# Kernel optimization log

Measured on AMD Instinct MI355X. Metric: run time of the kernel, lower is better.

Reference implementation:

```python
import math
import jax
import jax.numpy as jnp
from jax import lax

D_MODEL = 1024
BATCH = 4
SEQ = 4096
DEPTH = 4

GRID_W = 64
CTX_LEN = 256
N_MOD = 9
MACARON = 0.5
ALPHA = (2 * DEPTH) ** 0.25
BETA = (8 * DEPTH) ** -0.25
LN_EPS = 1e-5
RMS_EPS = 1e-6
F_TINY = 1e-20
FFN_HIDDEN = 2816

HG_DK = 128
HG_DV = 128
HG_HEADS = (D_MODEL // 2) // HG_DV
HG_K = HG_HEADS * HG_DK
HG_V = HG_HEADS * HG_DV
HG_CHUNK = 64
POOL_WINDOWS = (2, 4, 8, 16)
POOL_GROUPS = 4
POOL_WIDTH = D_MODEL // 2
POOL_GC = POOL_WIDTH // POOL_GROUPS
EVEN_SIZES = (HG_K, HG_V, HG_V, HG_K, HG_K, POOL_WIDTH)
EVEN_IN = sum(EVEN_SIZES)
EVEN_SPLITS = tuple(sum(EVEN_SIZES[:i + 1]) for i in range(len(EVEN_SIZES) - 1))
EVEN_MIX = HG_V + POOL_WIDTH

DA_HD = 64
DA_VD = 2 * DA_HD
DA_HEADS = D_MODEL // DA_VD
DA_QK = DA_HEADS * 2 * DA_HD
ODD_IN = 2 * DA_QK + DA_HEADS * DA_VD
ODD_MIX = DA_HEADS * DA_VD
Q_BLOCK = 128
ROPE_BASE = 10000.0
ROPE_AXIS = DA_HD // 2

N_EVEN = (DEPTH + 1) // 2
N_ODD = DEPTH // 2


def layer_norm(x, g, b):
    xf = x.astype(jnp.float32)
    mu = jnp.mean(xf, axis=-1, keepdims=True)
    xc = xf - mu
    var = jnp.mean(xc * xc, axis=-1, keepdims=True)
    y = xc * lax.rsqrt(var + LN_EPS) * g.astype(jnp.float32) + b.astype(jnp.float32)
    return y.astype(x.dtype)


def rms_norm(x, w):
    xf = x.astype(jnp.float32)
    y = xf * lax.rsqrt(jnp.mean(xf * xf, axis=-1, keepdims=True) + RMS_EPS)
    return (y * w.astype(jnp.float32)).astype(x.dtype)


def modulate(x, shift, scale):
    return x * (1.0 + scale) + shift


def swiglu(h, w_in, w_out):
    a, b = jnp.split(h @ w_in, 2, axis=-1)
    return (jax.nn.silu(a) * b) @ w_out


def ffn_substep(x, mods, w_in, w_out, g, b):
    shift, scale, gate = mods
    y = swiglu(modulate(x, shift, scale), w_in, w_out)
    return layer_norm(ALPHA * x + MACARON * gate * y, g, b)


def to_heads(a, hd):
    bsz, n, _ = a.shape
    return a.reshape(bsz, n, -1, hd).transpose(0, 2, 1, 3)


def from_heads(a):
    bsz, nh, n, hd = a.shape
    return a.transpose(0, 2, 1, 3).reshape(bsz, n, nh * hd)


def gla_chunk_scan(q, k, v, log_f, s0):
    bsz, nh, t, _ = q.shape
    dv = v.shape[-1]
    n = t // HG_CHUNK

    def to_chunks(a):
        return jnp.moveaxis(a.reshape(bsz, nh, n, HG_CHUNK, a.shape[-1]), 2, 0)

    causal = jnp.tril(jnp.ones((HG_CHUNK, HG_CHUNK), dtype=bool))

    def step(s, inp):
        qi, ki, vi, gi = inp
        b = jnp.cumsum(gi.astype(jnp.float32), axis=-2)
        diff = b[..., :, None, :] - b[..., None, :, :]
        decay = jnp.where(causal[:, :, None], jnp.exp(jnp.minimum(diff, 0.0)), 0.0)
        scores = jnp.einsum('bhtd,bhsd,bhtsd->bhts', qi, ki, decay)
        o = (jnp.einsum('bhts,bhsv->bhtv', scores, vi)
             + jnp.einsum('bhtd,bhdv->bhtv', qi * jnp.exp(b), s))
        b_last = b[..., -1:, :]
        s_new = (jnp.exp(b_last[..., 0, :])[..., None] * s
                 + jnp.einsum('bhsd,bhsv->bhdv', ki * jnp.exp(b_last - b), vi))
        return s_new, o

    s_fin, o = lax.scan(step, s0, (to_chunks(q), to_chunks(k), to_chunks(v), to_chunks(log_f)))
    o = jnp.moveaxis(o, 0, 2).reshape(bsz, nh, t, dv)
    return o, s_fin


def hgrn2_gates(f_raw, lb):
    z = to_heads(f_raw, HG_DK).astype(jnp.float32)
    lbh = lb.reshape(HG_HEADS, 1, HG_DK)
    f = lbh + (1.0 - lbh) * jax.nn.sigmoid(z)
    log_f = jnp.log(jnp.maximum(f, F_TINY))
    return log_f, 1.0 - f


def hgrn2_bidir(q_c, i_c, f_c, q_l, i_l, f_l, lb):
    flip = lambda a: jnp.flip(a, axis=2)
    bsz = q_c.shape[0]
    zero = jnp.zeros((bsz, HG_HEADS, HG_DK, HG_DV), jnp.float32)
    lf, k = hgrn2_gates(f_c[0], lb[0])
    o_cf, s_cf = gla_chunk_scan(q_c, k, i_c, lf, zero)
    lf, k = hgrn2_gates(f_l[0], lb[0])
    o_lf, _ = gla_chunk_scan(q_l, k, i_l, lf, s_cf)
    lf, k = hgrn2_gates(f_c[1], lb[1])
    o_cb, s_cb = gla_chunk_scan(flip(q_c), flip(k), flip(i_c), flip(lf), zero)
    lf, k = hgrn2_gates(f_l[1], lb[1])
    o_lb, _ = gla_chunk_scan(flip(q_l), flip(k), flip(i_l), flip(lf), s_cb)
    return o_cf + flip(o_cb), o_lf + flip(o_lb)


def multiscale_pool(u, pool_w, pool_scale):
    bsz, n, _ = u.shape
    uf = u.astype(jnp.float32)
    csum = jnp.concatenate([jnp.zeros((bsz, 1, POOL_WIDTH), jnp.float32), jnp.cumsum(uf, axis=1)], axis=1)
    pos = jnp.arange(n)
    groups = []
    for gi, w in enumerate(POOL_WINDOWS):
        lo = jnp.clip(pos - w // 2, 0, n)
        hi = jnp.clip(pos + (w - w // 2), 0, n)
        sl = slice(gi * POOL_GC, (gi + 1) * POOL_GC)
        win_sum = csum[:, hi, sl] - csum[:, lo, sl]
        count = (hi - lo).astype(jnp.float32)[None, :, None]
        groups.append(win_sum / count - uf[:, :, sl])
    pooled = jnp.stack(groups, axis=2)
    y = jnp.einsum('bngc,gcd->bngd', pooled, pool_w.astype(jnp.float32)).reshape(bsz, n, POOL_WIDTH)
    return (y * pool_scale.astype(jnp.float32)).astype(u.dtype)


def hgrn2_pool_mixer(h_lat, h_ctx, w_in, w_out, lb, norm_w, pool_w, pool_scale, need_ctx):
    def split(h):
        q, i, g, f_fw, f_bw, u = jnp.split(h @ w_in, EVEN_SPLITS, axis=-1)
        return to_heads(q, HG_DK) * HG_DK ** -0.5, to_heads(i, HG_DV), g, (f_fw, f_bw), u

    q_l, i_l, g_l, f_l, u_l = split(h_lat)
    q_c, i_c, g_c, f_c, u_c = split(h_ctx)
    o_c, o_l = hgrn2_bidir(q_c, i_c, f_c, q_l, i_l, f_l, lb)

    def readout(o, g, u):
        rec = from_heads(rms_norm(o, norm_w)).astype(u.dtype) * jax.nn.silu(g)
        return jnp.concatenate([rec, multiscale_pool(u, pool_w, pool_scale)], axis=-1) @ w_out

    y_lat = readout(o_l, g_l, u_l)
    y_ctx = readout(o_c, g_c, u_c) if need_ctx else None
    return y_lat, y_ctx


def axial_rope_tables(t):
    rows = t // GRID_W
    row = jnp.repeat(jnp.arange(rows, dtype=jnp.float32), GRID_W)
    col = jnp.tile(jnp.arange(GRID_W, dtype=jnp.float32), rows)
    inv_freq = ROPE_BASE ** (-jnp.arange(0, ROPE_AXIS, 2, dtype=jnp.float32) / ROPE_AXIS)
    ang_r = row[:, None] * inv_freq
    ang_c = col[:, None] * inv_freq
    ang = jnp.concatenate([ang_r, ang_r, ang_c, ang_c], axis=-1)
    return jnp.cos(ang), jnp.sin(ang)


def rotate_half(a):
    a1, a2 = jnp.split(a, 2, axis=-1)
    return jnp.concatenate([-a2, a1], axis=-1)


def apply_axial_rope(a, cos, sin):
    a_r, a_c = jnp.split(a, 2, axis=-1)
    return a * cos + jnp.concatenate([rotate_half(a_r), rotate_half(a_c)], axis=-1) * sin


def lambda_init(layer):
    return 0.8 - 0.6 * math.exp(-0.3 * layer)


def diff_attention_mixer(h_lat, h_ctx, w_in, w_out, lam_vec, sub_w, lam_init, need_ctx):
    bsz, t, _ = h_lat.shape

    def project(h):
        n = h.shape[1]
        q, k, v = jnp.split(h @ w_in, (DA_QK, 2 * DA_QK), axis=-1)
        q = q.reshape(bsz, n, DA_HEADS, 2, DA_HD).transpose(0, 2, 3, 1, 4) * DA_HD ** -0.5
        k = k.reshape(bsz, n, DA_HEADS, 2, DA_HD).transpose(0, 2, 3, 1, 4)
        return q, k, to_heads(v, DA_VD)

    q_l, k_l, v_l = project(h_lat)
    q_c, k_c, v_c = project(h_ctx)
    cos, sin = axial_rope_tables(t)
    q_l = apply_axial_rope(q_l, cos, sin).astype(h_lat.dtype)
    k_l = apply_axial_rope(k_l, cos, sin).astype(h_lat.dtype)
    lv = lam_vec.astype(jnp.float32)
    lam = jnp.exp(jnp.sum(lv[0] * lv[1])) - jnp.exp(jnp.sum(lv[2] * lv[3])) + lam_init

    def diff_attend(q, k, v):
        s = jnp.einsum('bhmqd,bhmkd->bhmqk', q, k).astype(jnp.float32)
        p = jax.nn.softmax(s, axis=-1)
        w = p[:, :, 0] - lam * p[:, :, 1]
        return jnp.einsum('bhqk,bhkv->bhqv', w.astype(v.dtype), v)

    k_all = jnp.concatenate([k_c, k_l], axis=3)
    v_all = jnp.concatenate([v_c, v_l], axis=2)
    n_blk = t // Q_BLOCK
    q_blocks = jnp.moveaxis(q_l.reshape(bsz, DA_HEADS, 2, n_blk, Q_BLOCK, DA_HD), 3, 0)
    o_l = lax.map(lambda qb: diff_attend(qb, k_all, v_all), q_blocks)
    o_l = jnp.moveaxis(o_l, 0, 2).reshape(bsz, DA_HEADS, t, DA_VD)

    def readout(o):
        return from_heads(rms_norm(o, sub_w) * (1.0 - lam_init)) @ w_out

    y_lat = readout(o_l)
    y_ctx = readout(diff_attend(q_c, k_c, v_c)) if need_ctx else None
    return y_lat, y_ctx


def setup_inputs(seed: int = 0) -> dict:
    key = jax.random.key(seed)
    ks = jax.random.split(key, 20)
    D = D_MODEL

    def nrm(k, shape, s):
        return jax.random.normal(k, shape, jnp.float32) * s

    return {
        'x': nrm(ks[0], (BATCH, SEQ, D), 1.0),
        'c': nrm(ks[1], (BATCH, D), 1.0),
        'ctx': nrm(ks[2], (BATCH, CTX_LEN, D), 1.0),
        'c_ctx': nrm(ks[3], (D,), 1.0),
        'w_ada': nrm(ks[4], (DEPTH, D, N_MOD * D), 0.5 * D ** -0.5),
        'b_ada': nrm(ks[5], (DEPTH, N_MOD * D), 0.02),
        'ln_g': 1.0 + nrm(ks[6], (DEPTH, 3, D), 0.02),
        'ln_b': nrm(ks[7], (DEPTH, 3, D), 0.02),
        'w_ffn_in': nrm(ks[8], (DEPTH, 2, D, 2 * FFN_HIDDEN), D ** -0.5),
        'w_ffn_out': nrm(ks[9], (DEPTH, 2, FFN_HIDDEN, D), BETA * FFN_HIDDEN ** -0.5),
        'w_in_even': nrm(ks[10], (N_EVEN, D, EVEN_IN), D ** -0.5),
        'w_out_even': nrm(ks[11], (N_EVEN, EVEN_MIX, D), BETA * EVEN_MIX ** -0.5),
        'hg_lb': nrm(ks[12], (N_EVEN, 2, HG_K), 0.5),
        'hg_norm_w': 1.0 + nrm(ks[13], (N_EVEN, HG_DV), 0.02),
        'pool_w': nrm(ks[14], (N_EVEN, POOL_GROUPS, POOL_GC, POOL_GC), POOL_GC ** -0.5),
        'pool_scale': 1.0 + nrm(ks[15], (N_EVEN, POOL_WIDTH), 0.1),
        'w_in_odd': nrm(ks[16], (N_ODD, D, ODD_IN), D ** -0.5),
        'w_out_odd': nrm(ks[17], (N_ODD, ODD_MIX, D), BETA * ODD_MIX ** -0.5),
        'da_lambda': nrm(ks[18], (N_ODD, 4, DA_HD), 0.1),
        'da_sub_w': 1.0 + nrm(ks[19], (N_ODD, DA_VD), 0.02),
    }


def reference(x, c, ctx, c_ctx, w_ada, b_ada, ln_g, ln_b, w_ffn_in, w_ffn_out,
              w_in_even, w_out_even, hg_lb, hg_norm_w, pool_w, pool_scale,
              w_in_odd, w_out_odd, da_lambda, da_sub_w):
    lb_soft = jax.nn.softmax(hg_lb.astype(jnp.float32), axis=0)
    lb_all = jnp.cumsum(lb_soft, axis=0) - lb_soft[0]
    c_act = jax.nn.silu(c)
# ... rest of the reference not shown
```

## Files before the change

kernel.hip:

```cpp
#include <hip/hip_runtime.h>
#include <hip/hip_cooperative_groups.h>
#include <cstdio>
namespace cg = cooperative_groups;

typedef __attribute__((ext_vector_type(8))) short bf16x8;
typedef __attribute__((ext_vector_type(4))) float f32x4;
typedef unsigned short u16;

#ifndef MULTI_LAUNCH
#define MULTI_LAUNCH 0
#endif

constexpr int D = 1024, NB = 4, SEQ = 4096, CTX = 256, FH = 2816;
constexpr int ML = NB * SEQ, MC = NB * CTX, MT = ML + MC;
constexpr int TK = CTX + SEQ;
constexpr int NCH = TK / 64;
constexpr float ALPHA = 1.6817928305074290f;
constexpr float LOG2E = 1.4426950408889634f;

constexpr size_t al256(size_t x) { return (x + 255) & ~(size_t)255; }
constexpr size_t OFF_WFI = 0;
constexpr size_t OFF_WFO = OFF_WFI + al256((size_t)4 * 2 * 5632 * 1024 * 2);
constexpr size_t OFF_WMI = OFF_WFO + al256((size_t)4 * 2 * 1024 * 2816 * 2);
constexpr size_t OFF_WMO = OFF_WMI + al256((size_t)4 * 3072 * 1024 * 2);
constexpr size_t OFF_WPL = OFF_WMO + al256((size_t)4 * 1024 * 1024 * 2);
constexpr size_t OFF_MODS = OFF_WPL + al256((size_t)2 * 4 * 128 * 128 * 2);
constexpr size_t OFF_LB = OFF_MODS + al256((size_t)4 * 5 * 9216 * 4);
constexpr size_t OFF_LAM = OFF_LB + al256((size_t)2 * 2 * 512 * 4);
constexpr size_t OFF_ROPE = OFF_LAM + 256;
constexpr size_t OFF_DEC = OFF_ROPE + al256((size_t)64 * 16 * 2 * 4);
constexpr size_t OFF_X = OFF_DEC + al256((size_t)32 * NCH * 128 * 4);
constexpr size_t OFF_H = OFF_X + al256((size_t)MT * 1024 * 4);
constexpr size_t OFF_PROJ = OFF_H + al256((size_t)MT * 1024 * 2);
constexpr size_t OFF_VT = OFF_PROJ + al256((size_t)MT * 3072 * 2);
constexpr size_t OFF_MIX = OFF_VT + al256((size_t)NB * 8 * 128 * TK * 2);
constexpr size_t OFF_POOLED = OFF_MIX + al256((size_t)MT * 1024 * 2);
constexpr size_t OFF_HID = OFF_POOLED + al256((size_t)MT * 512 * 2);
constexpr size_t OFF_Y = OFF_HID + al256((size_t)MT * FH * 2);
constexpr size_t OFF_END = OFF_Y + al256((size_t)MT * 1024 * 4);
constexpr size_t OFF_BAR = OFF_END;
constexpr size_t OFF_END2 = OFF_BAR + al256((size_t)3456 * 4);
constexpr size_t OFF_U = OFF_HID;
static_assert((size_t)32 * NCH * 16384 * 4 <= OFF_END - OFF_HID, "U alias too big");

struct P {
  const float *x, *c, *ctx, *c_ctx, *w_ada, *b_ada, *ln_g, *ln_b, *w_ffn_in, *w_ffn_out, *w_in_even, *w_out_even,
      *hg_lb, *hg_norm_w, *pool_w, *pool_scale, *w_in_odd, *w_out_odd, *da_lambda, *da_sub_w;
  float* out;
  char* ws;
};

typedef __attribute__((ext_vector_type(2))) __bf16 bf16v2;
typedef __attribute__((ext_vector_type(2))) float f32v2;
__device__ __forceinline__ unsigned pk2(float a, float b) {
  f32v2 v = {a, b};
  bf16v2 r = __builtin_convertvector(v, bf16v2);
  return *(unsigned*)&r;
}
__device__ __forceinline__ u16 f2bf(float f) { return (u16)(pk2(f, 0.f) & 0xffffu); }
__device__ __forceinline__ float bf2f(u16 h) { return __uint_as_float(((unsigned)h) << 16); }
__device__ __forceinline__ float sigm(float z) { return 1.f / (1.f + __expf(-z)); }
__device__ __forceinline__ float silu(float z) { return z / (1.f + __expf(-z)); }
__device__ __forceinline__ float ex2(float x) { return __builtin_amdgcn_exp2f(x); }
__device__ __forceinline__ void glds16(const void* g, void* l) {
  __builtin_amdgcn_global_load_lds((const unsigned*)g, (unsigned*)l, 16, 0, 0);
}
__device__ __forceinline__ int get_tid() { int t = threadIdx.x; asm volatile("" : "+v"(t)); return t; }
__device__ __forceinline__ int swz128(int row, int ch) { return row * 128 + ((ch ^ ((row >> 1) & 7)) << 4); }
__device__ __forceinline__ int swz256(int row, int ch) { return row * 256 + ((ch ^ (row & 15)) << 4); }
__device__ __forceinline__ f32x4 mfma16(bf16x8 a, bf16x8 b, f32x4 c) {
  return __builtin_amdgcn_mfma_f32_16x16x32_bf16(a, b, c, 0, 0, 0);
}
__device__ __forceinline__ float xor_sum(float v, int m) { return v + __shfl_xor(v, m, 64); }
__device__ __forceinline__ float xor_max(float v, int m) { return fmaxf(v, __shfl_xor(v, m, 64)); }
__device__ __forceinline__ void row_bpos(int row, int& b, int& pos) {
  if (row < ML) { b = row >> 12; pos = CTX + (row & 4095); }
  else { int r = row - ML; b = r >> 8; pos = r & 255; }
}
__device__ __forceinline__ int mod_row(int row) { return row < ML ? (row >> 12) : 4; }

constexpr int BM = 128, BN = 128, BK = 64;

template <class Epi>
__device__ __forceinline__ void gemm_tile(const u16* __restrict__ A, int lda, const u16* __restrict__ Bt, int ldb, int K,
                                          int m0, int n0, char* smem, const Epi& epi) {
  const int tid = get_tid(), lane = tid & 63, wid = tid >> 6, wr = wid >> 1, wc = wid & 1, fr = lane & 15, fq = lane >> 4;
  f32x4 acc[4][4];
#pragma unroll
  for (int m = 0; m < 4; ++m)
#pragma unroll
    for (int n = 0; n < 4; ++n) acc[m][n] = f32x4{0.f, 0.f, 0.f, 0.f};
  const int nk = K / BK;
  const u16* ga[4];
  const u16* gb[4];
#pragma unroll
  for (int i = 0; i < 4; ++i) {
    int q = tid + i * 256, row = q >> 3, ch = (q & 7) ^ ((row >> 1) & 7);
    ga[i] = A + (size_t)(m0 + row) * lda + ch * 8;
    gb[i] = Bt + (size_t)(n0 + row) * ldb + ch * 8;
  }
  __syncthreads();
#pragma unroll
  for (int i = 0; i < 4; ++i) {
    glds16(ga[i], smem + (tid + i * 256) * 16);
    glds16(gb[i], smem + 16384 + (tid + i * 256) * 16);
  }
  for (int kt = 0; kt < nk; ++kt) {
    __syncthreads();
    char* cur = smem + (kt & 1) * 32768;
    if (kt + 1 < nk) {
      char* nxt = smem + ((kt + 1) & 1) * 32768;
#pragma unroll
      for (int i = 0; i < 4; ++i) {
        glds16(ga[i] + (kt + 1) * BK, nxt + (tid + i * 256) * 16);
        glds16(gb[i] + (kt + 1) * BK, nxt + 16384 + (tid + i * 256) * 16);
      }
    }
#pragma unroll
    for (int ks = 0; ks < 2; ++ks) {
      bf16x8 a[4], b[4];
#pragma unroll
      for (int m = 0; m < 4; ++m) a[m] = *(const bf16x8*)(cur + swz128(wr * 64 + m * 16 + fr, ks * 4 + fq));
#pragma unroll
      for (int n = 0; n < 4; ++n) b[n] = *(const bf16x8*)(cur + 16384 + swz128(wc * 64 + n * 16 + fr, ks * 4 + fq));
#pragma unroll
      for (int m = 0; m < 4; ++m)
#pragma unroll
        for (int n = 0; n < 4; ++n) acc[m][n] = mfma16(b[n], a[m], acc[m][n]);
    }
  }
  epi(acc, m0 + wr * 64, n0 + wc * 64, fr, fq);
}

template <class Epi>
__device__ __forceinline__ void gemm_phase(const u16* A, int lda, const u16* Bt, int M, int N, int K, char* smem,
                                           const Epi& epi) {
  const int nM = M / BM, nN = N / BN, ntile = nM * nN;
  constexpr int WGM = 16;
  for (int t = blockIdx.x; t < ntile; t += gridDim.x) {
    int nig = WGM * nN, gid = t / nig, fm = gid * WGM, gsz = min(nM - fm, WGM);
    int pm = fm + (t % nig) % gsz, pn = (t % nig) / gsz;
    gemm_tile(A, lda, Bt, K, K, pm * BM, pn * BN, smem, epi);
  }
}

struct EpiSwiglu {
  u16* hid;
  __device__ __forceinline__ void operator()(f32x4 (&acc)[4][4], int rb, int cb, int fr, int fq) const {
#pragma unroll
    for (int m = 0; m < 4; ++m)
#pragma unroll
      for (int n = 0; n < 4; n += 2) {
        int row = rb + m * 16 + fr, hc = (cb >> 1) + (n >> 1) * 16 + fq * 4;
        uint2 v = {pk2(silu(acc[m][n][0]) * acc[m][n + 1][0], silu(acc[m][n][1]) * acc[m][n + 1][1]),
                   pk2(silu(acc[m][n][2]) * acc[m][n + 1][2], silu(acc[m][n][3]) * acc[m][n + 1][3])};
        *(uint2*)(hid + (size_t)row * FH + hc) = v;
      }
  }
};
struct EpiF32 {
  u16* y;
  __device__ __forceinline__ void operator()(f32x4 (&acc)[4][4], int rb, int cb, int fr, int fq) const {
#pragma unroll
    for (int m = 0; m < 4; ++m)
#pragma unroll
      for (int n = 0; n < 4; ++n)
        *(uint2*)(y + (size_t)(rb + m * 16 + fr) * D + cb + n * 16 + fq * 4) =
            uint2{pk2(acc[m][n][0], acc[m][n][1]), pk2(acc[m][n][2], acc[m][n][3])};
  }
};
struct EpiPool {
  u16* mix; const float* scale; int g;
  __device__ __forceinline__ void operator()(f32x4 (&acc)[4][4], int rb, int cb, int fr, int fq) const {
#pragma unroll
    for (int n = 0; n < 4; ++n) {
      int col = g * 128 + cb + n * 16 + fq * 4;
      float4 sc = *(const float4*)(scale + col);
#pragma unroll
      for (int m = 0; m < 4; ++m) {
        uint2 v = {pk2(acc[m][n][0] * sc.x, acc[m][n][1] * sc.y), pk2(acc[m][n][2] * sc.z, acc[m][n][3] * sc.w)};
        *(uint2*)(mix + (size_t)(rb + m * 16 + fr) * D + 512 + col) = v;
      }
    }
  }
};
__device__ __forceinline__ void store_vt(u16* vt, int nh, f32x4 (&acc)[4][4], int rb, int fcol0, int fr, int fq) {
#pragma unroll
  for (int m = 0; m < 4; ++m) {
    int row = rb + m * 16 + fr, b, pos;
    row_bpos(row, b, pos);
#pragma unroll
    for (int n = 0; n < 4; ++n) {
      int fc = fcol0 + n * 16 + fq * 4, h = fc >> 7, f = fc & 127;
      u16* o = vt + ((size_t)((b * nh + h) * 128 + f)) * TK + pos;
// ... 130 lines not shown
          const float* src = (l & 1) ? p.w_out_odd + (size_t)(l >> 1) * 1024 * 1024 : p.w_out_even + (size_t)(l >> 1) * 1024 * 1024;
          convert_tile(src, 1024, 1024, (u16*)(p.ws + OFF_WMO) + (size_t)l * 1024 * 1024, r - 4992, false, smem);
        }
      } else {
        int i2 = idx - 4 * 5248, eg = i2 >> 2, tile = i2 & 3;
        convert_tile(p.pool_w + (size_t)eg * 128 * 128, 128, 128, (u16*)(p.ws + OFF_WPL) + (size_t)eg * 128 * 128, tile, false, smem);
      }
    } else {
      float* LB = (float*)(p.ws + OFF_LB);
      for (int i = tid; i < 1024; i += 256) {
        float a0 = p.hg_lb[i], a1 = p.hg_lb[1024 + i];
        float mx = fmaxf(a0, a1), e0 = __expf(a0 - mx), e1 = __expf(a1 - mx);
        LB[i] = 0.f;
        LB[1024 + i] = e1 / (e0 + e1);
      }
      if (tid < 2) {
        const float* lv = p.da_lambda + tid * 256;
        float s0 = 0, s1 = 0;
        for (int i = 0; i < 64; ++i) { s0 += lv[i] * lv[64 + i]; s1 += lv[128 + i] * lv[192 + i]; }
        float li = 0.8f - 0.6f * expf(-0.3f * (float)(2 * tid + 1));
        ((float*)(p.ws + OFF_LAM))[tid] = expf(s0) - expf(s1) + li;
      }
      float* rope = (float*)(p.ws + OFF_ROPE);
      for (int i = tid; i < 1024; i += 256) {
        int pos = i >> 4, fi = i & 15;
        float inv = exp2f(-(float)fi * (13.287712379549449f / 16.f));
        float ang = (float)pos * inv;
        float k = rintf(ang * 0.15915494309189535f);
        float r = fmaf(-k, 6.28125f, ang);
        r = fmaf(-k, 1.9353071795864769e-3f, r);
        rope[i * 2] = cosf(r);
        rope[i * 2 + 1] = sinf(r);
      }
    }
  }
}

__device__ void phase_rows(const P& p, int mode, int l, int sub, int M, bool final_out) {
  const int tid = get_tid(), lane = tid & 63, wid = tid >> 6;
  float* X = (float*)(p.ws + OFF_X);
  const u16* Y = (const u16*)(p.ws + OFF_Y);
  u16* H = (u16*)(p.ws + OFF_H);
  const float* MODS = (const float*)(p.ws + OFF_MODS);
  int nl, si;
  if (mode == 0) { nl = 0; si = 0; }
  else if (sub == 0) { nl = l; si = 3; }
  else if (sub == 1) { nl = l; si = 6; }
  else { nl = l + 1; si = 0; }
  const float gs = (sub == 1) ? 1.f : 0.5f;
  const float* lg = p.ln_g + (size_t)(l * 3 + sub) * D;
  const float* lbp = p.ln_b + (size_t)(l * 3 + sub) * D;
  for (int row0 = (blockIdx.x * 4 + wid) * 2; row0 < M; row0 += gridDim.x * 8) {
    const int mr = mod_row(row0);
    float v[2][16];
    if (mode == 0) {
#pragma unroll
      for (int r = 0; r < 2; ++r) {
        const int row = row0 + r;
        const float* src = row < ML ? p.x + (size_t)row * D : p.ctx + (size_t)(row - ML) * D;
#pragma unroll
        for (int i = 0; i < 4; ++i) {
          float4 t = *(const float4*)(src + i * 256 + lane * 4);
          v[r][i * 4] = t.x; v[r][i * 4 + 1] = t.y; v[r][i * 4 + 2] = t.z; v[r][i * 4 + 3] = t.w;
        }
      }
    } else {
      const float* gate = MODS + (size_t)(l * 5 + mr) * 9216 + (2 + 3 * sub) * 1024;
      float4 xv[2][4]; uint2 yv[2][4]; float4 gv[4];
#pragma unroll
      for (int r = 0; r < 2; ++r)
#pragma unroll
        for (int i = 0; i < 4; ++i) {
          int c = i * 256 + lane * 4;
          xv[r][i] = *(const float4*)(X + (size_t)(row0 + r) * D + c);
          yv[r][i] = *(const uint2*)(Y + (size_t)(row0 + r) * D + c);
        }
#pragma unroll
      for (int i = 0; i < 4; ++i) gv[i] = *(const float4*)(gate + i * 256 + lane * 4);
      float s[2] = {0.f, 0.f};
#pragma unroll
      for (int r = 0; r < 2; ++r)
#pragma unroll
        for (int i = 0; i < 4; ++i) {
          float y0 = bf2f((u16)(yv[r][i].x & 0xffff)), y1 = bf2f((u16)(yv[r][i].x >> 16));
          float y2 = bf2f((u16)(yv[r][i].y & 0xffff)), y3 = bf2f((u16)(yv[r][i].y >> 16));
          v[r][i * 4] = ALPHA * xv[r][i].x + gs * gv[i].x * y0; v[r][i * 4 + 1] = ALPHA * xv[r][i].y + gs * gv[i].y * y1;
          v[r][i * 4 + 2] = ALPHA * xv[r][i].z + gs * gv[i].z * y2; v[r][i * 4 + 3] = ALPHA * xv[r][i].w + gs * gv[i].w * y3;
          s[r] += v[r][i * 4] + v[r][i * 4 + 1] + v[r][i * 4 + 2] + v[r][i * 4 + 3];
        }
#pragma unroll
      for (int o = 1; o < 64; o <<= 1) { s[0] = xor_sum(s[0], o); s[1] = xor_sum(s[1], o); }
      float q[2] = {0.f, 0.f};
#pragma unroll
      for (int r = 0; r < 2; ++r) {
        const float mu = s[r] * (1.f / 1024.f);
#pragma unroll
        for (int i = 0; i < 16; ++i) { v[r][i] -= mu; q[r] += v[r][i] * v[r][i]; }
      }
#pragma unroll
      for (int o = 1; o < 64; o <<= 1) { q[0] = xor_sum(q[0], o); q[1] = xor_sum(q[1], o); }
#pragma unroll
      for (int i = 0; i < 4; ++i) {
        int c = i * 256 + lane * 4;
        float4 g4 = *(const float4*)(lg + c), b4 = *(const float4*)(lbp + c);
#pragma unroll
        for (int r = 0; r < 2; ++r) {
          const float rstd = rsqrtf(q[r] * (1.f / 1024.f) + 1e-5f);
          v[r][i * 4] = v[r][i * 4] * rstd * g4.x + b4.x; v[r][i * 4 + 1] = v[r][i * 4 + 1] * rstd * g4.y + b4.y;
          v[r][i * 4 + 2] = v[r][i * 4 + 2] * rstd * g4.z + b4.z; v[r][i * 4 + 3] = v[r][i * 4 + 3] * rstd * g4.w + b4.w;
        }
      }
    }
    if (final_out) {
#pragma unroll
      for (int r = 0; r < 2; ++r)
#pragma unroll
        for (int i = 0; i < 4; ++i)
          *(float4*)(p.out + (size_t)(row0 + r) * D + i * 256 + lane * 4) =
              float4{v[r][i * 4], v[r][i * 4 + 1], v[r][i * 4 + 2], v[r][i * 4 + 3]};
      continue;
    }
    const float* sh = MODS + (size_t)(nl * 5 + mr) * 9216 + si * 1024;
#pragma unroll
    for (int i = 0; i < 4; ++i) {
      int c = i * 256 + lane * 4;
      float4 s4 = *(const float4*)(sh + c), c4 = *(const float4*)(sh + 1024 + c);
#pragma unroll
      for (int r = 0; r < 2; ++r) {
        *(float4*)(X + (size_t)(row0 + r) * D + c) = float4{v[r][i * 4], v[r][i * 4 + 1], v[r][i * 4 + 2], v[r][i * 4 + 3]};
        uint2 hv = {pk2(v[r][i * 4] * (1.f + c4.x) + s4.x, v[r][i * 4 + 1] * (1.f + c4.y) + s4.y),
                    pk2(v[r][i * 4 + 2] * (1.f + c4.z) + s4.z, v[r][i * 4 + 3] * (1.f + c4.w) + s4.w)};
        *(uint2*)(H + (size_t)(row0 + r) * D + c) = hv;
      }
    }
  }
}

__device__ void phase_attn(const P& p, int l, char* smem) {
  const int tid = get_tid(), lane = tid & 63, w = tid >> 6, fr = lane & 15, fq = lane >> 4;
  const u16* PROJ = (const u16*)(p.ws + OFF_PROJ);
  const u16* VT = (const u16*)(p.ws + OFF_VT);
  u16* MIX = (u16*)(p.ws + OFF_MIX);
  const float lam = ((const float*)(p.ws + OFF_LAM))[l >> 1];
  const float lam_init = 0.8f - 0.6f * expf(-0.3f * (float)l);
  const float* subw = p.da_sub_w + (l >> 1) * 128;
  const int n_items = (l == 3) ? 2048 : 2176;
  for (int item = blockIdx.x; item < n_items; item += gridDim.x) {
    int b, h, qrow0, nkt;
    if (item < 2048) { b = item >> 9; h = (item >> 6) & 7; qrow0 = b * 4096 + (item & 63) * 64; nkt = 68; }
    else { int it = item - 2048; b = it >> 5; h = (it >> 2) & 7; qrow0 = ML + b * 256 + (it & 3) * 64; nkt = 4; }
    bf16x8 qf[2][2];
    {
      const u16* qp = PROJ + (size_t)(qrow0 + w * 16 + fr) * 3072 + h * 128 + fq * 8;
#pragma unroll
      for (int m = 0; m < 2; ++m)
#pragma unroll
        for (int ks = 0; ks < 2; ++ks) qf[m][ks] = *(const bf16x8*)(qp + m * 64 + ks * 32);
    }
    f32x4 O[2][8];
#pragma unroll
    for (int m = 0; m < 2; ++m)
#pragma unroll
      for (int v = 0; v < 8; ++v) O[m][v] = f32x4{0.f, 0.f, 0.f, 0.f};
    float mrun[2] = {-1e30f, -1e30f}, lsum[2] = {0.f, 0.f};
    const u16* vbase = VT + (size_t)((b * 8 + h) * 128) * TK;
    auto stage = [&](int kt, char* buf) {
      const int krow0 = kt < 4 ? ML + b * 256 + kt * 64 : b * 4096 + (kt - 4) * 64;
#pragma unroll
      for (int i = 0; i < 4; ++i) {
        int q = tid + i * 256;
        int key = q >> 4, ch = (q & 15) ^ (key & 15);
        glds16(PROJ + (size_t)(krow0 + key) * 3072 + 1024 + h * 128 + ch * 8, buf + q * 16);
        int dv = q >> 3, c2 = (q & 7) ^ ((dv >> 1) & 7);
        glds16(vbase + (size_t)dv * TK + kt * 64 + c2 * 8, buf + 16384 + q * 16);
      }
    };
    __syncthreads();
    stage(0, smem);
    for (int kt = 0; kt < nkt; ++kt) {
      __syncthreads();
      char* cur = smem + (kt & 1) * 32768;
      if (kt + 1 < nkt) stage(kt + 1, smem + ((kt + 1) & 1) * 32768);
      bf16x8 pb[2][2];
#pragma unroll
      for (int m = 0; m < 2; ++m) {
        f32x4 s[4];
#pragma unroll
        for (int sf = 0; sf < 4; ++sf) {
          s[sf] = f32x4{0.f, 0.f, 0.f, 0.f};
#pragma unroll
          for (int ks = 0; ks < 2; ++ks) {
            bf16x8 a = *(const bf16x8*)(cur + swz256(sf * 16 + fr, m * 8 + ks * 4 + fq));
            s[sf] = mfma16(a, qf[m][ks], s[sf]);
          }
        }
        float tm = -1e30f;
#pragma unroll
        for (int sf = 0; sf < 4; ++sf)
#pragma unroll
          for (int j = 0; j < 4; ++j) tm = fmaxf(tm, s[sf][j]);
        tm = xor_max(tm, 16); tm = xor_max(tm, 32);
        if (__any(tm - mrun[m] > 6.f)) {
          const float mn = fmaxf(mrun[m], tm), sc = ex2(mrun[m] - mn);
          mrun[m] = mn;
          lsum[m] *= sc;
#pragma unroll
          for (int v = 0; v < 8; ++v) O[m][v] *= sc;
        }
        const float mn = mrun[m];
        float ps = 0.f;
#pragma unroll
        for (int sf = 0; sf < 4; ++sf)
#pragma unroll
          for (int j = 0; j < 4; ++j) { s[sf][j] = ex2(s[sf][j] - mn); ps += s[sf][j]; }
        lsum[m] += ps;
#pragma unroll
        for (int k2 = 0; k2 < 2; ++k2) {
          union { bf16x8 v; unsigned u[4]; } t;
          t.u[0] = pk2(s[2 * k2][0], s[2 * k2][1]); t.u[1] = pk2(s[2 * k2][2], s[2 * k2][3]);
          t.u[2] = pk2(s[2 * k2 + 1][0], s[2 * k2 + 1][1]); t.u[3] = pk2(s[2 * k2 + 1][2], s[2 * k2 + 1][3]);
          pb[m][k2] = t.v;
        }
      }
#pragma unroll
      for (int v = 0; v < 8; ++v) {
        const int dv = v * 16 + fr;
        union { bf16x8 v; uint2 u[2]; } a0, a1;
        a0.u[0] = *(const uint2*)(cur + 16384 + swz128(dv, (fq >> 1)) + (fq & 1) * 8);
        a0.u[1] = *(const uint2*)(cur + 16384 + swz128(dv, 2 + (fq >> 1)) + (fq & 1) * 8);
        a1.u[0] = *(const uint2*)(cur + 16384 + swz128(dv, 4 + (fq >> 1)) + (fq & 1) * 8);
        a1.u[1] = *(const uint2*)(cur + 16384 + swz128(dv, 6 + (fq >> 1)) + (fq & 1) * 8);
        O[0][v] = mfma16(a0.v, pb[0][0], O[0][v]);
        O[1][v] = mfma16(a0.v, pb[1][0], O[1][v]);
        O[0][v] = mfma16(a1.v, pb[0][1], O[0][v]);
        O[1][v] = mfma16(a1.v, pb[1][1], O[1][v]);
        if (v & 1) __builtin_amdgcn_sched_barrier(0);
      }
    }
    float l0 = xor_sum(xor_sum(lsum[0], 16), 32), l1 = xor_sum(xor_sum(lsum[1], 16), 32);
    const float i0 = 1.f / l0, i1 = lam / l1;
    float ssq = 0.f;
#pragma unroll
    for (int v = 0; v < 8; ++v)
#pragma unroll
      for (int j = 0; j < 4; ++j) { float o = O[0][v][j] * i0 - O[1][v][j] * i1; O[0][v][j] = o; ssq += o * o; }
    ssq = xor_sum(xor_sum(ssq, 16), 32);
    const float rs = rsqrtf(ssq * (1.f / 128.f) + 1e-6f) * (1.f - lam_init);
    u16* op = MIX + (size_t)(qrow0 + w * 16 + fr) * D + h * 128;
#pragma unroll
    for (int v = 0; v < 8; ++v) {
      int dv = v * 16 + fq * 4;
      float4 sw = *(const float4*)(subw + dv);
      uint2 o = {pk2(O[0][v][0] * rs * sw.x, O[0][v][1] * rs * sw.y), pk2(O[0][v][2] * rs * sw.z, O[0][v][3] * rs * sw.w)};
      *(uint2*)(op + dv) = o;
    }
  }
}

__device__ __forceinline__ void chunk_rows(int b, int cc_seq, int& row0, int& pos0) {
  if (cc_seq < 4) { row0 = ML + b * 256 + cc_seq * 64; pos0 = cc_seq * 64; }
  else { row0 = b * 4096 + (cc_seq - 4) * 64; pos0 = CTX + (cc_seq - 4) * 64; }
}
__device__ __forceinline__ int scan2tok(int c, int dir) {
  if (!dir) return c;
  return c < 4 ? 3 - c : 4 + 63 - (c - 4);
}

__device__ void hg_u_item(const P& p, int e, int item, char* smem) {
  const int tid = get_tid(), lane = tid & 63, wid = tid >> 6, wr = wid >> 1, wc = wid & 1, fr = lane & 15, fq = lane >> 4;
  const u16* PROJ = (const u16*)(p.ws + OFF_PROJ);
  const u16* IT = (const u16*)(p.ws + OFF_VT);
  float* U = (float*)(p.ws + OFF_U);
  float* DEC = (float*)(p.ws + OFF_DEC);
// ... 254 lines not shown
#define XB_XCNT(j)  (256  + 64 * (j))
#define XB_XSUB(j)  (1280 + 64 * (j))
#define XB_XGEN(j)  (2304 + 64 * (j))
#define XB_TOP      3328
#define XB_TOPGEN   3392
#define XCD_BAR_WORDS 3456
#define XB_SPIN_CAP (1u << 18)
__device__ __forceinline__ unsigned xb_ld(unsigned* p) { return __hip_atomic_load(p, __ATOMIC_RELAXED, __HIP_MEMORY_SCOPE_AGENT); }
__device__ __forceinline__ unsigned xb_add(unsigned* p, unsigned v) { return __hip_atomic_fetch_add(p, v, __ATOMIC_RELAXED, __HIP_MEMORY_SCOPE_AGENT); }
__device__ __forceinline__ unsigned xb_xcc_id() { return (unsigned)__builtin_amdgcn_s_getreg((3 << 11) | 20) & 0xFu; }
#define XB_SPIN(cond, bar) do { unsigned _sp = 0; while (cond) { __builtin_amdgcn_s_sleep(1); \
    if ((++_sp & 255u) == 0u) { if (xb_ld(&(bar)[XB_TMO])) break; if (_sp > XB_SPIN_CAP) { atomicAdd(&(bar)[XB_TMO], 1u); break; } } } } while (0)
struct GB { unsigned* bar; unsigned x, nloc, nx; };
__device__ __forceinline__ void gb_complete(unsigned* bar, unsigned x, unsigned& nloc, unsigned& nx) {
  const unsigned G = gridDim.x;
  unsigned sum, cnt, mine, sp = 0u;
  for (;;) {
    sum = 0u; cnt = 0u; mine = 0u;
#pragma unroll
    for (unsigned j = 0; j < 16; ++j) { const unsigned c = xb_ld(&bar[XB_XCNT(j)]); sum += c; cnt += (c > 0u) ? 1u : 0u; mine = (j == x) ? c : mine; }
    if (sum == G) break;
    __builtin_amdgcn_s_sleep(1);
    if ((++sp & 255u) == 0u) { if (xb_ld(&bar[XB_TMO])) break; if (sp > XB_SPIN_CAP) { atomicAdd(&bar[XB_TMO], 1u); break; } }
  }
  nloc = mine > 0u ? mine : 1u; nx = cnt > 0u ? cnt : 1u;
}
__device__ __forceinline__ void gbar(GB& b) {
  asm volatile("s_waitcnt vmcnt(0)" ::: "memory");
  __syncthreads();
  if (threadIdx.x == 0) {
    unsigned* bar = b.bar;
    __builtin_amdgcn_s_waitcnt(0);
    if (b.nloc == 0u) gb_complete(bar, b.x, b.nloc, b.nx);
    const unsigned nloc = b.nloc, nx = b.nx;
    const unsigned old = xb_add(&bar[XB_XSUB(b.x)], 1u);
    const unsigned gen = old / nloc;
    if (old + 1u == (gen + 1u) * nloc) {
      __builtin_amdgcn_fence(__ATOMIC_RELEASE, "agent");
      asm volatile("s_waitcnt vmcnt(0)" ::: "memory");
      const unsigned og = xb_add(&bar[XB_TOP], 1u);
      const unsigned tg = og / nx;
      if (og + 1u == (tg + 1u) * nx) xb_add(&bar[XB_TOPGEN], 1u);
      else XB_SPIN(xb_ld(&bar[XB_TOPGEN]) == tg, bar);
      __builtin_amdgcn_fence(__ATOMIC_ACQUIRE, "agent");
      xb_add(&bar[XB_XGEN(b.x)], 1u);
      asm volatile("s_waitcnt vmcnt(0)" ::: "memory");
    } else {
      XB_SPIN(xb_ld(&bar[XB_XGEN(b.x)]) == gen, bar);
      __builtin_amdgcn_fence(__ATOMIC_ACQUIRE, "agent");
      asm volatile("s_waitcnt vmcnt(0)" ::: "memory");
    }
  }
  __syncthreads();
}

constexpr int PH_PER_EVEN = 12, PH_PER_ODD = 10;
constexpr int N_PHASES = 2 + 2 * PH_PER_EVEN + 2 * PH_PER_ODD;

__device__ __forceinline__ void run_phase(const P& pin, int ph, char* smem) {
  P p = pin;
  asm volatile("" : "+s"(p.ws));
  asm volatile("" : "+s"(p.out));
  u16* H = (u16*)(p.ws + OFF_H);
  u16* HID = (u16*)(p.ws + OFF_HID);
  u16* Y = (u16*)(p.ws + OFF_Y);
  u16* PROJ = (u16*)(p.ws + OFF_PROJ);
  u16* VT = (u16*)(p.ws + OFF_VT);
  u16* MIX = (u16*)(p.ws + OFF_MIX);
  if (ph == 0) { phase_prep(p, smem); return; }
  if (ph == 1) { phase_rows(p, 0, 0, 0, MT, false); return; }
  int q = ph - 2, l;
  if (q < PH_PER_EVEN) l = 0;
  else if (q < PH_PER_EVEN + PH_PER_ODD) { l = 1; q -= PH_PER_EVEN; }
  else if (q < 2 * PH_PER_EVEN + PH_PER_ODD) { l = 2; q -= PH_PER_EVEN + PH_PER_ODD; }
  else { l = 3; q -= 2 * PH_PER_EVEN + PH_PER_ODD; }
  const bool even = !(l & 1), last = (l == 3);
  int step = q;
  if (!even && q >= 5) step = q + 2;
  const int Mpost = last ? ML : MT;
  const u16* WFI = (const u16*)(p.ws + OFF_WFI);
  const u16* WFO = (const u16*)(p.ws + OFF_WFO);
  switch (step) {
    case 0: gemm_phase(H, D, WFI + (size_t)(l * 2 + 0) * 5632 * 1024, MT, 5632, 1024, smem, EpiSwiglu{HID}); break;
    case 1: gemm_phase(HID, FH, WFO + (size_t)(l * 2 + 0) * 1024 * 2816, MT, 1024, 2816, smem, EpiF32{Y}); break;
    case 2: phase_rows(p, 1, l, 0, MT, false); break;
    case 3:
      if (even) gemm_phase(H, D, (const u16*)(p.ws + OFF_WMI) + (size_t)l * 3072 * 1024, MT, 3072, 1024, smem, EpiProjEven{PROJ, VT});
      else gemm_phase(H, D, (const u16*)(p.ws + OFF_WMI) + (size_t)l * 3072 * 1024, MT, 3072, 1024, smem,
                      EpiProjOdd{PROJ, VT, (const float*)(p.ws + OFF_ROPE)});
      break;
    case 4:
      if (even) {
        for (int it = blockIdx.x; it < 32 * NCH + MT / 32; it += gridDim.x) {
          if (it < 32 * NCH) hg_u_item(p, l >> 1, it, smem);
          else pool_item(p, it - 32 * NCH);
        }
      } else phase_attn(p, l, smem);
      break;
    case 5: {
      for (int it = blockIdx.x; it < 2048 + 4 * (MT / 128); it += gridDim.x) {
        if (it < 2048) hg_scan_item(p, it);
        else {
          int t = it - 2048, g = t / (MT / 128), mt = t % (MT / 128);
          gemm_tile((const u16*)(p.ws + OFF_POOLED) + g * 128, 512,
                    (const u16*)(p.ws + OFF_WPL) + (size_t)((l >> 1) * 4 + g) * 128 * 128, 128, 128, mt * 128, 0, smem,
                    EpiPool{MIX, p.pool_scale + (l >> 1) * 512, g});
        }
      }
    } break;
    case 6:
      for (int it = blockIdx.x; it < 16 * NCH; it += gridDim.x) hg_o_item(p, l >> 1, it, smem);
      break;
    case 7: gemm_phase(MIX, D, (const u16*)(p.ws + OFF_WMO) + (size_t)l * 1024 * 1024, Mpost, 1024, 1024, smem, EpiF32{Y}); break;
    case 8: phase_rows(p, 1, l, 1, Mpost, false); break;
    case 9: gemm_phase(H, D, WFI + (size_t)(l * 2 + 1) * 5632 * 1024, Mpost, 5632, 1024, smem, EpiSwiglu{HID}); break;
    case 10: gemm_phase(HID, FH, WFO + (size_t)(l * 2 + 1) * 1024 * 2816, Mpost, 1024, 2816, smem, EpiF32{Y}); break;
    case 11: phase_rows(p, 1, l, 2, Mpost, last); break;
  }
}

__global__ void __launch_bounds__(256, 2) mega(P p, int ph_lo, int ph_hi) {
  __shared__ __attribute__((aligned(16))) char smem[65536];
  GB gb;
  gb.bar = (unsigned*)(p.ws + OFF_BAR); gb.x = xb_xcc_id(); gb.nloc = 0u; gb.nx = 0u;
  if (threadIdx.x == 0) (void)xb_add(&gb.bar[XB_XCNT(gb.x)], 1u);
  for (int ph = ph_lo; ph < ph_hi; ++ph) {
    run_phase(p, ph, smem);
#ifdef DOUBLE_GEMM
    {
      int q = ph - 2, l = 0;
      if (ph >= 2) {
        if (q < 12) l = 0; else if (q < 22) { l = 1; q -= 12; } else if (q < 34) { l = 2; q -= 22; } else { l = 3; q -= 34; }
        int step = q; if ((l & 1) && q >= 5) step = q + 2;
        if (step == 0 || step == 1 || step == 3 || step == 7 || step == 9 || step == 10) run_phase(p, ph, smem);
      }
    }
#endif
#ifdef DOUBLE_ATT
    if (ph == 2 + 12 + 4 || ph == 2 + 34 + 4) run_phase(p, ph, smem);
#endif
    if (ph + 1 < ph_hi) {
      if (ph == ph_lo) cg::this_grid().sync();
      else gbar(gb);
    }
  }
}

extern "C" void kernel_launch(void* const* d_in, const int* in_sizes, int n_in, void* d_out, int out_size, void* d_ws,
                              size_t ws_size, hipStream_t stream) {
  static int grid_blocks = 0;
  if (!grid_blocks) {
    int dev = 0, cus = 0, per_cu = 0;
    hipGetDevice(&dev);
    hipDeviceGetAttribute(&cus, hipDeviceAttributeMultiprocessorCount, dev);
    hipOccupancyMaxActiveBlocksPerMultiprocessor(&per_cu, mega, 256, 0);
    if (per_cu > 2) per_cu = 2;
    grid_blocks = cus * per_cu;
  }
  if (ws_size < OFF_END2) { fprintf(stderr, "workspace too small: %zu < %zu\n", ws_size, (size_t)OFF_END); return; }
  P p{};
  const float** f = (const float**)&p;
  for (int i = 0; i < 20; ++i) f[i] = (const float*)d_in[i];
  p.out = (float*)d_out;
  p.ws = (char*)d_ws;
#if MULTI_LAUNCH
  for (int ph = 0; ph < N_PHASES; ++ph) hipLaunchKernelGGL(mega, dim3(grid_blocks), dim3(256), 0, stream, p, ph, ph + 1);
#else
  hipMemsetAsync((char*)d_ws + OFF_BAR, 0, XCD_BAR_WORDS * 4, stream);
  int lo = 0, hi = N_PHASES;
// ... 6 lines not shown
```

Baseline: 7.229 ms.

## Add XCD-aware tile mapping, split-K ctx FFN-out GEMM, and batched attention softmax max

GEMM tile assignment now gives each XCD (blockIdx & 7) a contiguous band of M tiles in groups of 8 N tiles, so tiles sharing operands run on the same XCD's L2. Attention work items are remapped so each XCD handles fixed (batch, head) pairs, and the softmax max reduction for both query fragments is merged, with the cross-lane shuffles run only when a rescale is needed. The ctx rows of the FFN output GEMM are split four ways along K into a new bf16 partial buffer, which the row-norm phase sums. This is meant to fix load imbalance from the small ctx tail and to improve cache locality, at the cost of extra workspace and bf16 rounding of the partial sums.

```diff
diff --git a/kernel.hip b/kernel.hip
--- a/kernel.hip
+++ b/kernel.hip
@@ -38,7 +38,8 @@
 constexpr size_t OFF_HID = OFF_POOLED + al256((size_t)MT * 512 * 2);
 constexpr size_t OFF_Y = OFF_HID + al256((size_t)MT * FH * 2);
 constexpr size_t OFF_END = OFF_Y + al256((size_t)MT * 1024 * 4);
-constexpr size_t OFF_BAR = OFF_END;
+constexpr size_t OFF_YC = OFF_END;
+constexpr size_t OFF_BAR = OFF_YC + al256((size_t)4 * MC * 1024 * 2);
 constexpr size_t OFF_END2 = OFF_BAR + al256((size_t)3456 * 4);
 constexpr size_t OFF_U = OFF_HID;
 static_assert((size_t)32 * NCH * 16384 * 4 <= OFF_END - OFF_HID, "U alias too big");
@@ -132,14 +133,24 @@
   epi(acc, m0 + wr * 64, n0 + wc * 64, fr, fq);
 }
 
+__device__ __forceinline__ bool xcd_tile(int it, int nM, int nN, int& pm, int& pn) {
+  const int xcd = blockIdx.x & 7, slot = blockIdx.x >> 3, nslot = gridDim.x >> 3;
+  const int mlo = (nM * xcd) >> 3, mhi = (nM * (xcd + 1)) >> 3, mcnt = mhi - mlo;
+  const int j = slot + it * nslot;
+  if (j >= mcnt * nN) return false;
+  const int per_ng = mcnt * 8;
+  const int ng = j / per_ng, r = j - ng * per_ng;
+  const int nrem = min(8, nN - ng * 8);
+  pm = mlo + r / nrem; pn = ng * 8 + r % nrem;
+  return true;
+}
 template <class Epi>
 __device__ __forceinline__ void gemm_phase(const u16* A, int lda, const u16* Bt, int M, int N, int K, char* smem,
                                            const Epi& epi) {
-  const int nM = M / BM, nN = N / BN, ntile = nM * nN;
-  constexpr int WGM = 16;
-  for (int t = blockIdx.x; t < ntile; t += gridDim.x) {
-    int nig = WGM * nN, gid = t / nig, fm = gid * WGM, gsz = min(nM - fm, WGM);
-    int pm = fm + (t % nig) % gsz, pn = (t % nig) / gsz;
+  const int nM = M / BM, nN = N / BN;
+  for (int it = 0;; ++it) {
+    int pm, pn;
+    if (!xcd_tile(it, nM, nN, pm, pn)) break;
     gemm_tile(A, lda, Bt, K, K, pm * BM, pn * BN, smem, epi);
   }
 }
@@ -376,6 +387,7 @@
   const float* lbp = p.ln_b + (size_t)(l * 3 + sub) * D;
   for (int row0 = (blockIdx.x * 4 + wid) * 2; row0 < M; row0 += gridDim.x * 8) {
     const int mr = mod_row(row0);
+    const bool ksplit = (mode == 1) && (sub != 1) && (row0 >= ML);
     float v[2][16];
     if (mode == 0) {
 #pragma unroll
@@ -397,8 +409,24 @@
         for (int i = 0; i < 4; ++i) {
           int c = i * 256 + lane * 4;
           xv[r][i] = *(const float4*)(X + (size_t)(row0 + r) * D + c);
-          yv[r][i] = *(const uint2*)(Y + (size_t)(row0 + r) * D + c);
+          if (!ksplit) yv[r][i] = *(const uint2*)(Y + (size_t)(row0 + r) * D + c);
         }
+      float ysum[2][16];
+      if (ksplit) {
+        const u16* YC = (const u16*)(p.ws + OFF_YC);
+#pragma unroll
+        for (int r = 0; r < 2; ++r)
+#pragma unroll
+          for (int i = 0; i < 4; ++i) {
+            int c = i * 256 + lane * 4;
+            uint2 t0 = *(const uint2*)(YC + ((size_t)0 * MC + row0 + r - ML) * D + c), t1 = *(const uint2*)(YC + ((size_t)1 * MC + row0 + r - ML) * D + c);
+            uint2 t2 = *(const uint2*)(YC + ((size_t)2 * MC + row0 + r - ML) * D + c), t3 = *(const uint2*)(YC + ((size_t)3 * MC + row0 + r - ML) * D + c);
+            ysum[r][i * 4] = __uint_as_float(t0.x << 16) + __uint_as_float(t1.x << 16) + __uint_as_float(t2.x << 16) + __uint_as_float(t3.x << 16);
+            ysum[r][i * 4 + 1] = __uint_as_float(t0.x & 0xffff0000u) + __uint_as_float(t1.x & 0xffff0000u) + __uint_as_float(t2.x & 0xffff0000u) + __uint_as_float(t3.x & 0xffff0000u);
+            ysum[r][i * 4 + 2] = __uint_as_float(t0.y << 16) + __uint_as_float(t1.y << 16) + __uint_as_float(t2.y << 16) + __uint_as_float(t3.y << 16);
+            ysum[r][i * 4 + 3] = __uint_as_float(t0.y & 0xffff0000u) + __uint_as_float(t1.y & 0xffff0000u) + __uint_as_float(t2.y & 0xffff0000u) + __uint_as_float(t3.y & 0xffff0000u);
+          }
+      }
 #pragma unroll
       for (int i = 0; i < 4; ++i) gv[i] = *(const float4*)(gate + i * 256 + lane * 4);
       float s[2] = {0.f, 0.f};
@@ -406,8 +434,12 @@
       for (int r = 0; r < 2; ++r)
 #pragma unroll
         for (int i = 0; i < 4; ++i) {
-          float y0 = bf2f((u16)(yv[r][i].x & 0xffff)), y1 = bf2f((u16)(yv[r][i].x >> 16));
-          float y2 = bf2f((u16)(yv[r][i].y & 0xffff)), y3 = bf2f((u16)(yv[r][i].y >> 16));
+          float y0, y1, y2, y3;
+          if (ksplit) { y0 = ysum[r][i * 4]; y1 = ysum[r][i * 4 + 1]; y2 = ysum[r][i * 4 + 2]; y3 = ysum[r][i * 4 + 3]; }
+          else {
+            y0 = bf2f((u16)(yv[r][i].x & 0xffff)); y1 = bf2f((u16)(yv[r][i].x >> 16));
+            y2 = bf2f((u16)(yv[r][i].y & 0xffff)); y3 = bf2f((u16)(yv[r][i].y >> 16));
+          }
           v[r][i * 4] = ALPHA * xv[r][i].x + gs * gv[i].x * y0; v[r][i * 4 + 1] = ALPHA * xv[r][i].y + gs * gv[i].y * y1;
           v[r][i * 4 + 2] = ALPHA * xv[r][i].z + gs * gv[i].z * y2; v[r][i * 4 + 3] = ALPHA * xv[r][i].w + gs * gv[i].w * y3;
           s[r] += v[r][i * 4] + v[r][i * 4 + 1] + v[r][i * 4 + 2] + v[r][i * 4 + 3];
@@ -468,11 +500,17 @@
   const float lam = ((const float*)(p.ws + OFF_LAM))[l >> 1];
   const float lam_init = 0.8f - 0.6f * expf(-0.3f * (float)l);
   const float* subw = p.da_sub_w + (l >> 1) * 128;
-  const int n_items = (l == 3) ? 2048 : 2176;
-  for (int item = blockIdx.x; item < n_items; item += gridDim.x) {
+  const int xcd = blockIdx.x & 7, slot = blockIdx.x >> 3, nslot = gridDim.x >> 3;
+  const int n_virt = (l == 3) ? 256 : 272;
+  for (int idx = slot; idx < n_virt; idx += nslot) {
     int b, h, qrow0, nkt;
-    if (item < 2048) { b = item >> 9; h = (item >> 6) & 7; qrow0 = b * 4096 + (item & 63) * 64; nkt = 68; }
-    else { int it = item - 2048; b = it >> 5; h = (it >> 2) & 7; qrow0 = ML + b * 256 + (it & 3) * 64; nkt = 4; }
+    if (idx < 256) {
+      const int bh = (idx >> 6) * 8 + xcd;
+      b = bh >> 3; h = bh & 7; qrow0 = b * 4096 + (idx & 63) * 64; nkt = 68;
+    } else {
+      const int cs = idx - 256, bh = (cs >> 2) * 8 + xcd;
+      b = bh >> 3; h = bh & 7; qrow0 = ML + b * 256 + (cs & 3) * 64; nkt = 4;
+    }
     bf16x8 qf[2][2];
     {
       const u16* qp = PROJ + (size_t)(qrow0 + w * 16 + fr) * 3072 + h * 128 + fq * 8;
@@ -506,43 +544,48 @@
       char* cur = smem + (kt & 1) * 32768;
       if (kt + 1 < nkt) stage(kt + 1, smem + ((kt + 1) & 1) * 32768);
       bf16x8 pb[2][2];
-#pragma unroll
-      for (int m = 0; m < 2; ++m) {
-        f32x4 s[4];
-#pragma unroll
-        for (int sf = 0; sf < 4; ++sf) {
-          s[sf] = f32x4{0.f, 0.f, 0.f, 0.f};
+      f32x4 s[2][4];
+#pragma unroll
+      for (int sf = 0; sf < 4; ++sf) {
+        s[0][sf] = f32x4{0.f, 0.f, 0.f, 0.f};
+        s[1][sf] = f32x4{0.f, 0.f, 0.f, 0.f};
+#pragma unroll
+        for (int m = 0; m < 2; ++m)
 #pragma unroll
           for (int ks = 0; ks < 2; ++ks) {
             bf16x8 a = *(const bf16x8*)(cur + swz256(sf * 16 + fr, m * 8 + ks * 4 + fq));
-            s[sf] = mfma16(a, qf[m][ks], s[sf]);
+            s[m][sf] = mfma16(a, qf[m][ks], s[m][sf]);
           }
-        }
-        float tm = -1e30f;
-#pragma unroll
-        for (int sf = 0; sf < 4; ++sf)
-#pragma unroll
-          for (int j = 0; j < 4; ++j) tm = fmaxf(tm, s[sf][j]);
-        tm = xor_max(tm, 16); tm = xor_max(tm, 32);
-        if (__any(tm - mrun[m] > 6.f)) {
-          const float mn = fmaxf(mrun[m], tm), sc = ex2(mrun[m] - mn);
-          mrun[m] = mn;
-          lsum[m] *= sc;
-#pragma unroll
-          for (int v = 0; v < 8; ++v) O[m][v] *= sc;
-        }
+      }
+      float tm0 = -1e30f, tm1 = -1e30f;
+#pragma unroll
+      for (int sf = 0; sf < 4; ++sf)
+#pragma unroll
+        for (int j = 0; j < 4; ++j) { tm0 = fmaxf(tm0, s[0][sf][j]); tm1 = fmaxf(tm1, s[1][sf][j]); }
+      if (__any(fmaxf(tm0 - mrun[0], tm1 - mrun[1]) > 6.f)) {
+        tm0 = xor_max(tm0, 16); tm1 = xor_max(tm1, 16);
+        tm0 = xor_max(tm0, 32); tm1 = xor_max(tm1, 32);
+        const float mn0 = fmaxf(mrun[0], tm0), sc0 = ex2(mrun[0] - mn0);
+        const float mn1 = fmaxf(mrun[1], tm1), sc1 = ex2(mrun[1] - mn1);
+        mrun[0] = mn0; mrun[1] = mn1;
+        lsum[0] *= sc0; lsum[1] *= sc1;
+#pragma unroll
+        for (int v = 0; v < 8; ++v) { O[0][v] *= sc0; O[1][v] *= sc1; }
+      }
+#pragma unroll
+      for (int m = 0; m < 2; ++m) {
         const float mn = mrun[m];
         float ps = 0.f;
 #pragma unroll
         for (int sf = 0; sf < 4; ++sf)
 #pragma unroll
-          for (int j = 0; j < 4; ++j) { s[sf][j] = ex2(s[sf][j] - mn); ps += s[sf][j]; }
+          for (int j = 0; j < 4; ++j) { s[m][sf][j] = ex2(s[m][sf][j] - mn); ps += s[m][sf][j]; }
         lsum[m] += ps;
 #pragma unroll
         for (int k2 = 0; k2 < 2; ++k2) {
           union { bf16x8 v; unsigned u[4]; } t;
-          t.u[0] = pk2(s[2 * k2][0], s[2 * k2][1]); t.u[1] = pk2(s[2 * k2][2], s[2 * k2][3]);
-          t.u[2] = pk2(s[2 * k2 + 1][0], s[2 * k2 + 1][1]); t.u[3] = pk2(s[2 * k2 + 1][2], s[2 * k2 + 1][3]);
+          t.u[0] = pk2(s[m][2 * k2][0], s[m][2 * k2][1]); t.u[1] = pk2(s[m][2 * k2][2], s[m][2 * k2][3]);
+          t.u[2] = pk2(s[m][2 * k2 + 1][0], s[m][2 * k2 + 1][1]); t.u[3] = pk2(s[m][2 * k2 + 1][2], s[m][2 * k2 + 1][3]);
           pb[m][k2] = t.v;
         }
       }
@@ -903,6 +946,25 @@
     }
   }
   __syncthreads();
+}
+
+__device__ __forceinline__ void ffn_out_phase(const P& p, const u16* HID, const u16* Wt, int M, char* smem) {
+  u16* Y = (u16*)(p.ws + OFF_Y);
+  u16* YC = (u16*)(p.ws + OFF_YC);
+  for (int it = 0;; ++it) {
+    int pm, pn;
+    if (!xcd_tile(it, ML / 128, 8, pm, pn)) break;
+    gemm_tile(HID, FH, Wt, FH, FH, pm * 128, pn * 128, smem, EpiF32{Y});
+  }
+  if (M > ML) {
+    for (int u = blockIdx.x; u < 256; u += gridDim.x) {
+      {
+      const int ks = u & 3, ct = u >> 2, pm = ct >> 3, pn = ct & 7;
+      gemm_tile(HID + ks * 704, FH, Wt + ks * 704, FH, 704, ML + pm * 128, pn * 128, smem,
+                EpiF32{YC + ((size_t)ks * MC - ML) * D});
+      }
+    }
+  }
 }
 
 constexpr int PH_PER_EVEN = 12, PH_PER_ODD = 10;
@@ -933,7 +995,7 @@
   const u16* WFO = (const u16*)(p.ws + OFF_WFO);
   switch (step) {
     case 0: gemm_phase(H, D, WFI + (size_t)(l * 2 + 0) * 5632 * 1024, MT, 5632, 1024, smem, EpiSwiglu{HID}); break;
-    case 1: gemm_phase(HID, FH, WFO + (size_t)(l * 2 + 0) * 1024 * 2816, MT, 1024, 2816, smem, EpiF32{Y}); break;
+    case 1: ffn_out_phase(p, HID, WFO + (size_t)(l * 2 + 0) * 1024 * 2816, MT, smem); break;
     case 2: phase_rows(p, 1, l, 0, MT, false); break;
     case 3:
       if (even) gemm_phase(H, D, (const u16*)(p.ws + OFF_WMI) + (size_t)l * 3072 * 1024, MT, 3072, 1024, smem, EpiProjEven{PROJ, VT});
@@ -965,7 +1027,7 @@
     case 7: gemm_phase(MIX, D, (const u16*)(p.ws + OFF_WMO) + (size_t)l * 1024 * 1024, Mpost, 1024, 1024, smem, EpiF32{Y}); break;
     case 8: phase_rows(p, 1, l, 1, Mpost, false); break;
     case 9: gemm_phase(H, D, WFI + (size_t)(l * 2 + 1) * 5632 * 1024, Mpost, 5632, 1024, smem, EpiSwiglu{HID}); break;
-    case 10: gemm_phase(HID, FH, WFO + (size_t)(l * 2 + 1) * 1024 * 2816, Mpost, 1024, 2816, smem, EpiF32{Y}); break;
+    case 10: ffn_out_phase(p, HID, WFO + (size_t)(l * 2 + 1) * 1024 * 2816, Mpost, smem); break;
     case 11: phase_rows(p, 1, l, 2, Mpost, last); break;
   }
 }
```

New measurement: 6.984 ms. 3.4% less time.
